# Performance work log

Hardware: AMD Instinct MI355X
Metric: run time of the kernel (lower is better)

Reference implementation:

```python
"""Bidirectional hybrid encoder layer (Hymba-style parallel head groups).

One combined input projection feeds two token mixers that read the same
(post-normalised) residual stream:
  * differential attention (Diff-Transformer) with symmetric ALiBi, 8 heads,
    swept over 128-query blocks;
  * order-2 Hyena gated long convolution with bidirectional implicit filters
    (forward + backward, each of length L = SEQ) applied via FFT.
Both group outputs are normalised, concatenated and mapped by one output
projection, followed by a dense squared-ReLU MLP. DeepNorm post-LN residuals.

Inputs: x (BATCH, SEQ, D_MODEL) float32 plus per-layer parameters stacked on a
leading DEPTH axis. Output: (BATCH, SEQ, D_MODEL).
"""
import math
import jax, jax.numpy as jnp
from jax import lax
import numpy as np

D_MODEL = 2048
BATCH = 8
SEQ = 2048
DEPTH = 1

MIX_WIDTH = D_MODEL
ATTN_WIDTH = MIX_WIDTH // 2
HYENA_WIDTH = MIX_WIDTH - ATTN_WIDTH
N_HEADS = 8
HEAD_DIM = ATTN_WIDTH // N_HEADS // 2
V_HEAD_DIM = 2 * HEAD_DIM
Q_BLOCK = 128
SHORT_CONV = 3
FILTER_EMB = 33
FILTER_HIDDEN = 64
DECAY_FAST = 0.3
DECAY_SLOW = 1.5
DECAY_TARGET = 1e-2
DECAY_SHIFT = 0.0
D_FF = 4 * D_MODEL
ALPHA = (2.0 * DEPTH) ** 0.25
BETA = (8.0 * DEPTH) ** -0.25
EPS = 1e-5
IN_COLS = 3 * ATTN_WIDTH + 3 * HYENA_WIDTH


def layer_norm(x, g, b):
    xf = x.astype(jnp.float32)
    mu = jnp.mean(xf, axis=-1, keepdims=True)
    var = jnp.mean(jnp.square(xf - mu), axis=-1, keepdims=True)
    y = (xf - mu) * lax.rsqrt(var + EPS) * g.astype(jnp.float32) + b.astype(jnp.float32)
    return y.astype(x.dtype)


def rms_norm(x, g):
    xf = x.astype(jnp.float32)
    y = xf * lax.rsqrt(jnp.mean(jnp.square(xf), axis=-1, keepdims=True) + EPS)
    return y * g.astype(jnp.float32)


def alibi_slopes(n_heads):
    return jnp.asarray(np.array([2.0 ** (-8.0 * (h + 1) / n_heads) for h in range(n_heads)], dtype=np.float32))


def diff_attention(q, k, v, lam, slopes):
    B, S = q.shape[0], q.shape[1]
    nb = S // Q_BLOCK
    scale = HEAD_DIM ** -0.5
    qb = jnp.moveaxis(q.reshape(B, nb, Q_BLOCK, N_HEADS, 2, HEAD_DIM), 1, 0)
    starts = jnp.arange(nb, dtype=jnp.int32) * Q_BLOCK
    key_pos = jnp.arange(S, dtype=jnp.int32)

    def block(args):
        q_i, start = args
        s = jnp.einsum("bqhcd,bkhcd->bhcqk", q_i, k, preferred_element_type=jnp.float32) * scale
        q_pos = start + jnp.arange(Q_BLOCK, dtype=jnp.int32)
        dist = jnp.abs(q_pos[:, None] - key_pos[None, :]).astype(jnp.float32)
        s = s - slopes[None, :, None, None, None] * dist[None, None, None]
        p = jax.nn.softmax(s, axis=-1)
        a = p[:, :, 0] - lam * p[:, :, 1]
        return jnp.einsum("bhqk,bkhe->bqhe", a.astype(v.dtype), v, preferred_element_type=jnp.float32)

    o = lax.map(block, (qb, starts))
    return jnp.moveaxis(o, 0, 1).reshape(B, S, N_HEADS, V_HEAD_DIM)


def hyena_filters(L, w1, b1, freq, w2, b2, w3):
    f32 = jnp.float32
    t = jnp.linspace(0.0, 1.0, L, dtype=f32)[:, None]
    bands = (FILTER_EMB - 1) // 2
    w = 2.0 * math.pi * jnp.arange(L, dtype=f32)[:, None] / L
    f = jnp.linspace(1e-4, bands - 1, bands, dtype=f32)[None, :]
    z = jnp.concatenate([t, jnp.cos(f * w), -jnp.sin(f * w)], axis=-1)
    fr = freq.astype(f32)
    h = jnp.sin(fr * (z @ w1.astype(f32) + b1.astype(f32)))
    h = jnp.sin(fr * (h @ w2.astype(f32) + b2.astype(f32)))
    h = h @ w3.astype(f32)
    max_decay = math.log(DECAY_TARGET) / DECAY_FAST
    min_decay = math.log(DECAY_TARGET) / DECAY_SLOW
    deltas = jnp.linspace(min_decay, max_decay, HYENA_WIDTH, dtype=f32)
    decay = jnp.exp(-t * jnp.abs(deltas)[None, :])
    h = h * (jnp.tile(decay, (1, 2)) + DECAY_SHIFT)
    return h[:, :HYENA_WIDTH], h[:, HYENA_WIDTH:]


def hyena_mixer(u, conv_w, conv_b, w1, b1, freq, w2, b2, w3, d_skip):
    L = u.shape[1]
    pad = SHORT_CONV // 2
    up = jnp.pad(u, ((0, 0), (pad, pad), (0, 0)))
    z = conv_b
    for j in range(SHORT_CONV):
        z = z + up[:, j:j + L] * conv_w[j]
    x1, x2, v = jnp.split(z, 3, axis=-1)
    hf, hb = hyena_filters(L, w1, b1, freq, w2, b2, w3)
    kern = jnp.concatenate([hf, jnp.zeros((1, HYENA_WIDTH), jnp.float32), hb[1:][::-1]], axis=0)
    n = 2 * L
    vg = (v * x2).astype(jnp.float32)
    y = jnp.fft.irfft(jnp.fft.rfft(vg, n=n, axis=1) * jnp.fft.rfft(kern, n=n, axis=0)[None], n=n, axis=1)[:, :L]
    y = y + vg * d_skip.astype(jnp.float32)
    return y * x1.astype(jnp.float32)


def setup_inputs(seed: int = 0) -> dict:
    key = jax.random.key(seed)
    ks = jax.random.split(key, 26)
    nrm = lambda k, s: jax.random.normal(k, s, dtype=jnp.float32)
    col_scale = np.ones((IN_COLS,), dtype=np.float32)
    col_scale[2 * ATTN_WIDTH:3 * ATTN_WIDTH] = BETA
    col_scale[3 * ATTN_WIDTH + 2 * HYENA_WIDTH:] = BETA
    return {
        "x": nrm(ks[0], (BATCH, SEQ, D_MODEL)),
        "w_in": nrm(ks[1], (DEPTH, D_MODEL, IN_COLS)) * (D_MODEL ** -0.5) * jnp.asarray(col_scale),
        "lambda_q1": nrm(ks[2], (DEPTH, HEAD_DIM)) * 0.1,
        "lambda_k1": nrm(ks[3], (DEPTH, HEAD_DIM)) * 0.1,
        "lambda_q2": nrm(ks[4], (DEPTH, HEAD_DIM)) * 0.1,
        "lambda_k2": nrm(ks[5], (DEPTH, HEAD_DIM)) * 0.1,
        "subln_g": 1.0 + 0.02 * nrm(ks[6], (DEPTH, V_HEAD_DIM)),
        "conv_w": nrm(ks[7], (DEPTH, SHORT_CONV, 3 * HYENA_WIDTH)) * (SHORT_CONV ** -0.5),
        "conv_b": 0.02 * nrm(ks[8], (DEPTH, 3 * HYENA_WIDTH)),
        "filt_w1": nrm(ks[9], (DEPTH, FILTER_EMB, FILTER_HIDDEN)) * (FILTER_EMB ** -0.5),
        "filt_b1": 0.1 * nrm(ks[10], (DEPTH, FILTER_HIDDEN)),
        "filt_freq": 1.0 + 0.01 * nrm(ks[11], (DEPTH, FILTER_HIDDEN)),
        "filt_w2": nrm(ks[12], (DEPTH, FILTER_HIDDEN, FILTER_HIDDEN)) * (FILTER_HIDDEN ** -0.5),
        "filt_b2": 0.1 * nrm(ks[13], (DEPTH, FILTER_HIDDEN)),
        "filt_w3": nrm(ks[14], (DEPTH, FILTER_HIDDEN, 2 * HYENA_WIDTH)) * (FILTER_HIDDEN ** -0.5) * 0.1,
        "hyena_skip": nrm(ks[15], (DEPTH, HYENA_WIDTH)),
        "hyena_gain": 1.0 + 0.02 * nrm(ks[16], (DEPTH, HYENA_WIDTH)),
        "w_out": nrm(ks[17], (DEPTH, MIX_WIDTH, D_MODEL)) * (MIX_WIDTH ** -0.5) * BETA,
        "ln1_g": 1.0 + 0.02 * nrm(ks[18], (DEPTH, D_MODEL)),
        "ln1_b": 0.02 * nrm(ks[19], (DEPTH, D_MODEL)),
        "w_ff1": nrm(ks[20], (DEPTH, D_MODEL, D_FF)) * (D_MODEL ** -0.5) * BETA,
        "w_ff2": nrm(ks[21], (DEPTH, D_FF, D_MODEL)) * (D_FF ** -0.5) * BETA,
        "ln2_g": 1.0 + 0.02 * nrm(ks[22], (DEPTH, D_MODEL)),
        "ln2_b": 0.02 * nrm(ks[23], (DEPTH, D_MODEL)),
    }


def reference(x, w_in, lambda_q1, lambda_k1, lambda_q2, lambda_k2, subln_g, conv_w, conv_b,
              filt_w1, filt_b1, filt_freq, filt_w2, filt_b2, filt_w3, hyena_skip, hyena_gain,
              w_out, ln1_g, ln1_b, w_ff1, w_ff2, ln2_g, ln2_b):
    B, S, _ = x.shape
    A = ATTN_WIDTH
    slopes = alibi_slopes(N_HEADS)
    for l in range(DEPTH):
        lam_init = 0.8 - 0.6 * math.exp(-0.3 * l)
        proj = jnp.einsum("bsd,dn->bsn", x, w_in[l])
        q = proj[..., :A].reshape(B, S, N_HEADS, 2, HEAD_DIM)
        k = proj[..., A:2 * A].reshape(B, S, N_HEADS, 2, HEAD_DIM)
        v = proj[..., 2 * A:3 * A].reshape(B, S, N_HEADS, V_HEAD_DIM)
        lam = (jnp.exp(jnp.sum(lambda_q1[l].astype(jnp.float32) * lambda_k1[l].astype(jnp.float32)))
               - jnp.exp(jnp.sum(lambda_q2[l].astype(jnp.float32) * lambda_k2[l].astype(jnp.float32)))
               + lam_init)
        att = diff_attention(q, k, v, lam, slopes)
        att = (rms_norm(att, subln_g[l]) * (1.0 - lam_init)).reshape(B, S, A).astype(x.dtype)
        hy = hyena_mixer(proj[..., 3 * A:], conv_w[l], conv_b[l], filt_w1[l], filt_b1[l], filt_freq[l],
                         filt_w2[l], filt_b2[l], filt_w3[l], hyena_skip[l])
        hy = rms_norm(hy, hyena_gain[l]).astype(x.dtype)
        mix = jnp.einsum("bsm,md->bsd", jnp.concatenate([att, hy], axis=-1), w_out[l])
        x = layer_norm(ALPHA * x + mix, ln1_g[l], ln1_b[l])
        h = jnp.square(jax.nn.relu(jnp.einsum("bsd,df->bsf", x, w_ff1[l])))
        x = layer_norm(ALPHA * x + jnp.einsum("bsf,fd->bsd", h, w_ff2[l]), ln2_g[l], ln2_b[l])
    return x
```

## Files before the change

### kernel.hip

```cpp
#include <hip/hip_runtime.h>
#include <hip/hip_cooperative_groups.h>
#include <cstdio>
#include <cstdint>
namespace cg = cooperative_groups;
namespace pg8 {
#define PG8_LAS __attribute__((address_space(3)))
typedef unsigned short bf16_t;
typedef short bf16x8 __attribute__((ext_vector_type(8)));
typedef float f32x4 __attribute__((ext_vector_type(4)));
typedef unsigned u32x4 __attribute__((ext_vector_type(4)));
constexpr int BM = 256, BK = 64, HALF = 128, HTB = HALF * BK * 2  , STAGE_BYTES = 8 * HTB, NXCD = 8, WGM = 8;

__host__ __device__ __forceinline__ int lds_byte(int r, int c) { const int st = (r >> 4) * 2 + (c >> 5), rr = r & 15, cc = c & 31, ob = rr * 64 + cc * 2; return st * 1024 + (ob ^ (((ob >> 9) & 1) << 5)); }
__host__ __device__ __forceinline__ void stage_rc(int b, int& R, int& C) { const int st = b / 1024, sb = b % 1024, swz = sb ^ (((sb >> 9) & 1) << 5); R = (st >> 1) * 16 + swz / 64; C = (st & 1) * 32 + (swz % 64) / 2; }
__host__ __device__ __forceinline__ int perm32(int rho) { const int n = rho >> 4, i = rho & 15; return 8 * (i >> 2) + 4 * n + (i & 3); }

struct Unit { int pm, pn; };
struct Gemm { const bf16_t* A; const bf16_t* Bt; int M, N, K; };

struct StaticOrder {
    int nM, nN, nwg, G, c;
    __host__ __device__ void init(int M, int N, int G_, int c_) { nM = M / BM; nN = N / BM; nwg = nM * nN; G = G_; c = c_; }
    __host__ __device__ bool next(int i, Unit& u) const {
        const long L = (long)i * G + c; if (L >= nwg) return false;
// ... 32 lines not shown
    const float* base; float* out; int ldc; float alpha;
    __device__ __forceinline__ void operator()(const f32x4 (&acc)[2][2][4][2], const Unit& u, int wr, int wc, int fr, int fq) const {
        const int col0 = u.pn * BM + wc * 32 + 4 * fq;
#pragma unroll
        for (int ai = 0; ai < 2; ++ai)
#pragma unroll
            for (int m = 0; m < 4; ++m) { const size_t off = (size_t)(u.pm * BM + ai * HALF + wr * 64 + m * 16 + fr) * ldc + col0;
#pragma unroll
                for (int bj = 0; bj < 2; ++bj)
#pragma unroll
                    for (int n = 0; n < 2; ++n) { const f32x4 bs = *(const f32x4*)(base + off + bj * HALF + n * 16); const f32x4 o = bs * alpha + acc[ai][bj][m][n]; *(f32x4*)(out + off + bj * HALF + n * 16) = o; }
                asm volatile("" ::: "memory"); }
    }
};
template <class Epi, class Sched, bool ALIGN_EPI = false, bool SP2 = false>
__device__ __forceinline__ void gemm_phase(PG8_LAS unsigned char* lds, const Gemm g, const Sched& S, const Epi& E) {
    const int tid = threadIdx.x, wid = __builtin_amdgcn_readfirstlane(tid >> 6), lane = tid & 63, wr = wid >> 2, wc = wid & 3, fr = lane & 15, fq = lane >> 4;
    const int K = g.K, nt = K / BK;
    unsigned voffA[2], voffB[2];
#pragma unroll
    for (int i = 0; i < 2; ++i) { int R, C; stage_rc(tid * 16 + i * 8192, R, C); const int Rb = Epi::PERM ? ((R & ~31) + perm32(R & 31)) : R;
        voffA[i] = (unsigned)(R * K + C) * 2u; voffB[i] = (unsigned)(Rb * K + C) * 2u; }
    const size_t kstep = (size_t)(BK * 2);
    const size_t hstep = (size_t)HALF * K * 2;
    const size_t tstep = 2 * hstep;
    const unsigned ldsw = (unsigned)wid * 1024u;
    const int aoff = lds_byte(wr * 64 + fr, fq * 8), boff = lds_byte(wc * 32 + fr, fq * 8);
#define PG8_SA(b, h) (((b) * 2 + (h)) * HTB)
#define PG8_SB(b, h) ((4 + (b) * 2 + (h)) * HTB)
#define PG8_STAGE(bufoff, gbase, voff) do { _Pragma("unroll") for (int _i = 0; _i < 2; ++_i) \
        __builtin_amdgcn_global_load_lds((const unsigned*)((const char*)(gbase) + (voff)[_i]), (PG8_LAS unsigned*)(lds + (bufoff) + ldsw + _i * 8192), 16, 0, 0); } while (0)
#define PG8_LDA(dst, b, h) do { _Pragma("unroll") for (int m = 0; m < 4; ++m) _Pragma("unroll") for (int k = 0; k < 2; ++k) dst[m][k] = *(const PG8_LAS bf16x8*)(lds + PG8_SA(b, h) + aoff + m * 2048 + k * 1024); } while (0)
#define PG8_LDB(dst, b, h) do { _Pragma("unroll") for (int n = 0; n < 2; ++n) _Pragma("unroll") for (int k = 0; k < 2; ++k) dst[n][k] = *(const PG8_LAS bf16x8*)(lds + PG8_SB(b, h) + boff + n * 2048 + k * 1024); } while (0)
#define PG8_MMA(ai, bj, At, Bt) do { __builtin_amdgcn_s_setprio(1); _Pragma("unroll") for (int m = 0; m < 4; ++m) _Pragma("unroll") for (int n = 0; n < 2; ++n) _Pragma("unroll") for (int k = 0; k < 2; ++k) \
        acc[ai][bj][m][n] = __builtin_amdgcn_mfma_f32_16x16x32_bf16(Bt[n][k], At[m][k], acc[ai][bj][m][n], 0, 0, 0); __builtin_amdgcn_s_setprio(0); } while (0)
#define PG8_WAIT_V(n) asm volatile("s_waitcnt vmcnt(" #n ")" ::: "memory")
#define PG8_WAIT_L(n) asm volatile("s_waitcnt lgkmcnt(" #n ")" ::: "memory")
#define PG8_BAR __builtin_amdgcn_s_barrier()
#define PG8_SCHED __builtin_amdgcn_sched_barrier(0)
    Unit cur, nxt; int ui = 0;
    if (!S.next(0, cur)) return;
    f32x4 acc[2][2][4][2];
#pragma unroll
    for (int a = 0; a < 2; ++a)
#pragma unroll
        for (int b = 0; b < 2; ++b)
#pragma unroll
            for (int m = 0; m < 4; ++m)
#pragma unroll
                for (int n = 0; n < 2; ++n) acc[a][b][m][n] = (f32x4){0.f, 0.f, 0.f, 0.f};
    bf16x8 At[4][2], B0[2][2], B1[2][2];
    const char* cA = (const char*)g.A + (size_t)cur.pm * tstep; const char* cB = (const char*)g.Bt + (size_t)cur.pn * tstep;
    S.a_ready(cur);
    if constexpr (SP2) {
        PG8_STAGE(PG8_SB(0, 0), cB, voffB); PG8_STAGE(PG8_SB(0, 1), cB + hstep, voffB); PG8_STAGE(PG8_SA(0, 0), cA, voffA); PG8_STAGE(PG8_SA(0, 1), cA + hstep, voffA);
        if (wr == 1) PG8_BAR;
        PG8_WAIT_V(2); PG8_BAR;
        PG8_STAGE(PG8_SB(1, 0), cB + kstep, voffB); PG8_STAGE(PG8_SA(1, 0), cA + kstep, voffA); PG8_STAGE(PG8_SB(1, 1), cB + hstep + kstep, voffB);
        PG8_WAIT_V(6); PG8_BAR;
    } else {
        PG8_STAGE(PG8_SB(0, 0), cB, voffB); PG8_STAGE(PG8_SA(0, 0), cA, voffA); PG8_STAGE(PG8_SB(0, 1), cB + hstep, voffB); PG8_STAGE(PG8_SA(0, 1), cA + hstep, voffA);
        if (wr == 1) PG8_BAR;
        PG8_WAIT_V(4); PG8_BAR;
        PG8_STAGE(PG8_SB(1, 0), cB + kstep, voffB); PG8_STAGE(PG8_SA(1, 0), cA + kstep, voffA); PG8_STAGE(PG8_SB(1, 1), cB + hstep + kstep, voffB);
        PG8_WAIT_V(6); PG8_BAR;
    }
    for (;;) {
        const bool has_next = S.next(ui + 1, nxt);
        const char* nA = has_next ? (const char*)g.A + (size_t)nxt.pm * tstep : cA; const char* nB = has_next ? (const char*)g.Bt + (size_t)nxt.pn * tstep : cB;
        for (int t = 0; t < nt; t += 2) {
            const bool last = (t == nt - 2);
            const char* a1 = cA + (size_t)(t + 1) * kstep;
            const char* a2 = last ? nA : cA + (size_t)(t + 2) * kstep; const char* b2 = last ? nB : cB + (size_t)(t + 2) * kstep;
            const char* a3 = a2 + kstep; const char* b3 = b2 + kstep;
            if (last && has_next) S.a_ready(nxt);
            if constexpr (SP2) {
            PG8_LDB(B0, 0, 0); PG8_LDB(B1, 0, 1); PG8_SCHED; PG8_LDA(At, 0, 0); PG8_STAGE(PG8_SA(1, 1), a1 + hstep, voffA);
            PG8_WAIT_V(8); PG8_WAIT_L(0); PG8_BAR; PG8_MMA(0, 0, At, B0); PG8_MMA(0, 1, At, B1); PG8_BAR; PG8_SCHED;
            PG8_LDA(At, 0, 1); PG8_STAGE(PG8_SB(0, 0), b2, voffB); PG8_STAGE(PG8_SB(0, 1), b2 + hstep, voffB); PG8_STAGE(PG8_SA(0, 0), a2, voffA);
            PG8_WAIT_V(8); PG8_WAIT_L(0); PG8_BAR; PG8_MMA(1, 0, At, B0); PG8_MMA(1, 1, At, B1); PG8_BAR; PG8_SCHED;
            PG8_LDB(B0, 1, 0); PG8_LDB(B1, 1, 1); PG8_SCHED; PG8_LDA(At, 1, 0); PG8_STAGE(PG8_SA(0, 1), a2 + hstep, voffA);
            PG8_WAIT_V(8); PG8_WAIT_L(0); PG8_BAR; PG8_MMA(0, 0, At, B0); PG8_MMA(0, 1, At, B1); PG8_BAR; PG8_SCHED;
            PG8_LDA(At, 1, 1); PG8_STAGE(PG8_SB(1, 0), b3, voffB); PG8_STAGE(PG8_SB(1, 1), b3 + hstep, voffB); PG8_STAGE(PG8_SA(1, 0), a3, voffA);
            PG8_WAIT_V(8); PG8_WAIT_L(0); PG8_BAR; PG8_MMA(1, 0, At, B0); PG8_MMA(1, 1, At, B1); PG8_BAR; PG8_SCHED;
            } else {
            PG8_LDB(B0, 0, 0); PG8_SCHED; PG8_LDA(At, 0, 0); PG8_STAGE(PG8_SA(1, 1), a1 + hstep, voffA);
            PG8_WAIT_L(8); PG8_BAR; PG8_WAIT_L(0); PG8_MMA(0, 0, At, B0); PG8_BAR; PG8_SCHED;
            PG8_LDB(B1, 0, 1); PG8_STAGE(PG8_SB(0, 0), b2, voffB);
            PG8_BAR; PG8_WAIT_L(0); PG8_MMA(0, 1, At, B1); PG8_BAR;
            PG8_LDA(At, 0, 1); PG8_STAGE(PG8_SA(0, 0), a2, voffA);
            PG8_BAR; PG8_WAIT_L(0); PG8_MMA(1, 0, At, B0); PG8_BAR; PG8_SCHED;
            PG8_STAGE(PG8_SB(0, 1), b2 + hstep, voffB);
            PG8_WAIT_V(6); PG8_BAR; PG8_MMA(1, 1, At, B1); PG8_BAR;
            PG8_LDB(B0, 1, 0); PG8_SCHED; PG8_LDA(At, 1, 0); PG8_STAGE(PG8_SA(0, 1), a2 + hstep, voffA);
            PG8_WAIT_L(8); PG8_BAR; PG8_WAIT_L(0); PG8_MMA(0, 0, At, B0); PG8_BAR; PG8_SCHED;
            PG8_LDB(B1, 1, 1); PG8_STAGE(PG8_SB(1, 0), b3, voffB);
            PG8_BAR; PG8_WAIT_L(0); PG8_MMA(0, 1, At, B1); PG8_BAR;
            PG8_LDA(At, 1, 1); PG8_STAGE(PG8_SA(1, 0), a3, voffA);
            PG8_BAR; PG8_WAIT_L(0); PG8_MMA(1, 0, At, B0); PG8_BAR; PG8_SCHED;
            PG8_STAGE(PG8_SB(1, 1), b3 + hstep, voffB);
            PG8_WAIT_V(6); PG8_BAR; PG8_MMA(1, 1, At, B1); PG8_BAR;
            }
        }
        if constexpr (ALIGN_EPI) { if (wr == 0) PG8_BAR; }
        if constexpr (!Epi::AFTER_DRAIN) { E(acc, cur, wr, wc, fr, fq); S.done(cur); }
        if (!has_next) break;
#pragma unroll
        for (int a = 0; a < 2; ++a)
#pragma unroll
            for (int b = 0; b < 2; ++b)
#pragma unroll
                for (int m = 0; m < 4; ++m)
#pragma unroll
                    for (int n = 0; n < 2; ++n) acc[a][b][m][n] = (f32x4){0.f, 0.f, 0.f, 0.f};
        cur = nxt; cA = nA; cB = nB; ++ui;
        if constexpr (ALIGN_EPI) { if (wr == 1) PG8_BAR; }
    }
    PG8_WAIT_V(0);
    if constexpr (!ALIGN_EPI) { if (wr == 0) PG8_BAR; }
    PG8_BAR;
    if constexpr (Epi::AFTER_DRAIN) { E.fused(acc, cur, wr, wc, fr, fq, lds, wid, lane); S.done(cur); }
#undef PG8_SA
#undef PG8_SB
#undef PG8_STAGE
#undef PG8_LDA
#undef PG8_LDB
#undef PG8_MMA
#undef PG8_WAIT_V
#undef PG8_WAIT_L
#undef PG8_BAR
#undef PG8_SCHED
}
}
#define LAS __attribute__((address_space(3)))
typedef pg8::bf16_t bf16;
typedef unsigned u32x4 __attribute__((ext_vector_type(4)));
typedef unsigned u32x2 __attribute__((ext_vector_type(2)));
typedef float f32x4 __attribute__((ext_vector_type(4)));
typedef float f32x16 __attribute__((ext_vector_type(16)));
typedef short bf16x8 __attribute__((ext_vector_type(8)));
typedef short s16x4 __attribute__((ext_vector_type(4)));
constexpr int NWAVES = 8, NTHR = 512;
constexpr int DM = 2048, BATCH = 8, SEQ = 2048, M = BATCH * SEQ, INC = 6144, DFF = 8192, NCH = 1024;
constexpr float ALPHA = 1.189207115002721f;
constexpr float LN_EPS = 1e-5f, LOG2E = 1.4426950408889634f, QSCALE = 0.125f * LOG2E;
constexpr size_t MiB = 1u << 20;
constexpr size_t WS_WIN = 1 * MiB, WS_WOUT = 25 * MiB, WS_WFF1 = 33 * MiB, WS_WFF2 = 65 * MiB;
constexpr size_t WS_XB = 97 * MiB;
constexpr size_t WS_PROJ = 161 * MiB;
constexpr size_t WS_X1B = 353 * MiB;
constexpr size_t WS_YT = 353 * MiB, WS_VGT = 417 * MiB, WS_X1T = 449 * MiB, WS_FILT = 481 * MiB;
constexpr size_t WS_H = 97 * MiB;
constexpr size_t WS_END = 489 * MiB;
constexpr int LDS_BYTES = 131072;

__device__ __forceinline__ unsigned pk2(float lo, float hi) { return pg8::cvt_pk_bf16(lo, hi); }
__device__ __forceinline__ unsigned short f2bf(float f) { unsigned u = __builtin_bit_cast(unsigned, f); return (unsigned short)((u + 0x7fffu + ((u >> 16) & 1u)) >> 16); }
__device__ __forceinline__ float bflo(unsigned w) { return __uint_as_float(w << 16); }
__device__ __forceinline__ float bfhi(unsigned w) { return __uint_as_float(w & 0xffff0000u); }
__device__ __forceinline__ float wave_sum(float v) {
#pragma unroll
    for (int o = 1; o < 64; o <<= 1) v += __shfl_xor(v, o);
    return v;
}
__device__ __forceinline__ float half_swap_max(float v) { auto rr = __builtin_amdgcn_permlane32_swap(__float_as_uint(v), __float_as_uint(v), false, false); return fmaxf(__uint_as_float(rr[0]), __uint_as_float(rr[1])); }
__device__ __forceinline__ float half_swap_sum(float v) { auto rr = __builtin_amdgcn_permlane32_swap(__float_as_uint(v), __float_as_uint(v), false, false); return __uint_as_float(rr[0]) + __uint_as_float(rr[1]); }

struct Frame {
    LAS unsigned char* lds;
    int tid, lane, wave, vcu, G;
    const float *x, *w_in, *lq1, *lk1, *lq2, *lk2, *subg, *conv_w, *conv_b, *fw1, *fb1, *ffreq, *fw2, *fb2, *fw3, *hskip, *hgain, *w_out, *ln1g, *ln1b, *w_ff1, *w_ff2, *ln2g, *ln2b;
    float* out;
    bf16 *WinT, *WoutT, *Wff1T, *Wff2T, *xb, *mix, *proj, *x1b, *yT, *vgT, *x1T, *filt, *hbuf;
};

__device__ __forceinline__ void p0_transpose_item(const float* W, int K, int N, bf16* WT, LAS float* scr, int item, int lane) {
    const int nblk = N / 32, kb = item / nblk, nb = item % nblk, k0 = 64 * kb, n0 = 32 * nb;
#pragma unroll 8
    for (int i = 0; i < 32; ++i) { const int kk = 2 * i + (lane >> 5); scr[kk * 33 + (lane & 31)] = W[(size_t)(k0 + kk) * N + n0 + (lane & 31)]; }
    asm volatile("s_waitcnt lgkmcnt(0)" ::: "memory");
    const int c = lane & 7;
#pragma unroll
    for (int j = 0; j < 4; ++j) { const int n = (lane >> 3) + 8 * j; const LAS float* s = scr + (8 * c) * 33 + n;
        u32x4 o; o.x = pk2(s[0 * 33], s[1 * 33]); o.y = pk2(s[2 * 33], s[3 * 33]); o.z = pk2(s[4 * 33], s[5 * 33]); o.w = pk2(s[6 * 33], s[7 * 33]);
        *(u32x4*)(WT + (size_t)(n0 + n) * K + k0 + 8 * c) = o; }
    asm volatile("s_waitcnt lgkmcnt(0)" ::: "memory");
}
__device__ __forceinline__ void filter_item(Frame& F, int it) {
    LAS float* zs = (LAS float*)F.lds; LAS float* h1s = zs + 16 * 33; LAS float* h2s = h1s + 16 * 64;
    const int tid = F.tid, l0 = it * 16;
    for (int idx = tid; idx < 16 * 33; idx += NTHR) { const int r = idx / 33, e = idx - r * 33, l = l0 + r; float val;
        if (e == 0) val = (float)l / 2047.0f;
        else { const int j = (e - 1) & 15; const float f = 1e-4f + (float)j * ((15.0f - 1e-4f) / 15.0f); const float w = (6.283185307179586f * (float)l) / 2048.0f; const float a = f * w; val = (e <= 16) ? __cosf(a) : -__sinf(a); }
        zs[idx] = val; }
    __syncthreads();
    for (int idx = tid; idx < 1024; idx += NTHR) { const int r = idx >> 6, o = idx & 63; float a = F.fb1[o];
        for (int e = 0; e < 33; ++e) a += zs[r * 33 + e] * F.fw1[e * 64 + o];
        h1s[idx] = __sinf(F.ffreq[o] * a); }
    __syncthreads();
    for (int idx = tid; idx < 1024; idx += NTHR) { const int r = idx >> 6, o = idx & 63; float a = F.fb2[o];
        for (int e = 0; e < 64; ++e) a += h1s[r * 64 + e] * F.fw2[e * 64 + o];
        h2s[idx] = __sinf(F.ffreq[o] * a); }
    __syncthreads();
    const int n0 = tid * 4;
    f32x4 acc[16];
#pragma unroll
    for (int r = 0; r < 16; ++r) acc[r] = (f32x4){0.f, 0.f, 0.f, 0.f};
    for (int k = 0; k < 64; k += 4) {
        const f32x4 w0 = *(const f32x4*)(F.fw3 + (size_t)(k + 0) * 2048 + n0), w1 = *(const f32x4*)(F.fw3 + (size_t)(k + 1) * 2048 + n0),
                    w2 = *(const f32x4*)(F.fw3 + (size_t)(k + 2) * 2048 + n0), w3 = *(const f32x4*)(F.fw3 + (size_t)(k + 3) * 2048 + n0);
#pragma unroll
        for (int r = 0; r < 16; ++r) { const f32x4 hv = *(const LAS f32x4*)(h2s + r * 64 + k); acc[r] += w0 * hv.x + w1 * hv.y + w2 * hv.z + w3 * hv.w; }
    }
    const int ch0 = n0 & 1023; const bool fwd = n0 < 1024;
    const float DMIN = -3.0701134573253945f, DMAX = -15.350567286626972f;
#pragma unroll
    for (int e = 0; e < 4; ++e) { const int ch = ch0 + e; const float ad = fabsf(DMIN + (float)ch * ((DMAX - DMIN) / 1023.0f)); bf16* dst = F.filt + (size_t)ch * 4096;
#pragma unroll
        for (int r = 0; r < 16; ++r) { const int l = l0 + r; const float tl = (float)l / 2047.0f; const float val = acc[r][e] * __expf(-tl * ad);
            if (fwd) dst[2048 - l] = f2bf(val); else if (l >= 1) dst[2048 + l] = f2bf(val); }
        if (it == 0 && fwd) dst[0] = 0; }
    __syncthreads();
}
__device__ __forceinline__ void h1_item(Frame& F, int item) {
    const int cblk = item & 15, sblk = (item >> 4) & 31, b = item >> 9;
    const int tid = F.tid, s_l = tid >> 3, cg8 = tid & 7;
    const int s = sblk * 64 + s_l, c = cblk * 64 + cg8 * 8;
    const bf16* row = F.proj + ((size_t)(b * SEQ + s)) * INC + 3072 + c;
    float z[3][8];
#pragma unroll
    for (int a = 0; a < 3; ++a) { const bf16* p = row + a * 1024;
        u32x4 um = (u32x4){0u, 0u, 0u, 0u}, up = (u32x4){0u, 0u, 0u, 0u}; const u32x4 u0 = *(const u32x4*)p;
        if (s > 0) um = *(const u32x4*)(p - INC);
        if (s < SEQ - 1) up = *(const u32x4*)(p + INC);
        const float* cw = F.conv_w + a * 1024 + c; const float* cb = F.conv_b + a * 1024 + c;
#pragma unroll
        for (int e2 = 0; e2 < 4; ++e2) {
            const float m0 = bflo(um[e2]), m1 = bfhi(um[e2]), c0 = bflo(u0[e2]), c1 = bfhi(u0[e2]), p0 = bflo(up[e2]), p1 = bfhi(up[e2]);
            z[a][2 * e2]     = cb[2 * e2]     + m0 * cw[2 * e2]     + c0 * cw[3072 + 2 * e2]     + p0 * cw[6144 + 2 * e2];
            z[a][2 * e2 + 1] = cb[2 * e2 + 1] + m1 * cw[2 * e2 + 1] + c1 * cw[3072 + 2 * e2 + 1] + p1 * cw[6144 + 2 * e2 + 1]; } }
    LAS unsigned short* tv = (LAS unsigned short*)F.lds; LAS unsigned short* tx = tv + 64 * 66;
#pragma unroll
    for (int e = 0; e < 8; ++e) { tv[(cg8 * 8 + e) * 66 + s_l] = f2bf(z[2][e] * z[1][e]); tx[(cg8 * 8 + e) * 66 + s_l] = f2bf(z[0][e]); }
    __syncthreads();
    { const int c_l = tid >> 3, chunk = tid & 7;
      const LAS unsigned* pv = (const LAS unsigned*)(F.lds + c_l * 132 + chunk * 16); const LAS unsigned* px = (const LAS unsigned*)(F.lds + 64 * 132 + c_l * 132 + chunk * 16);
      u32x4 ov, ox; ov.x = pv[0]; ov.y = pv[1]; ov.z = pv[2]; ov.w = pv[3]; ox.x = px[0]; ox.y = px[1]; ox.z = px[2]; ox.w = px[3];
      const size_t go = ((size_t)((cblk * 64 + c_l) * 8 + b)) * 2048 + sblk * 64 + chunk * 8;
      *(u32x4*)(F.vgT + go) = ov; *(u32x4*)(F.x1T + go) = ox; }
    __syncthreads();
}
namespace att {
constexpr int KOFF = 0, VOFF = 32768, QOFF = 65536;
__device__ __forceinline__ int toff(int row, int ch) { return 256 * row + 16 * (ch ^ (((row & 3) << 2) | ((row >> 2) & 3))); }
#define MFMA32(a, b, c) __builtin_amdgcn_mfma_f32_32x32x16_bf16((a), (b), (c), 0, 0, 0)
__device__ __forceinline__ void glds16(const void* gsrc, unsigned lds_dst) { unsigned keep;
    asm volatile("s_mov_b32 %0, m0\n\ts_mov_b32 m0, %2\n\ts_nop 0\n\tglobal_load_lds_dwordx4 %1, off\n\ts_mov_b32 m0, %0" : "=&s"(keep) : "v"(gsrc), "s"(lds_dst) : "memory"); }
__device__ __forceinline__ float a_add(float a, float b) { float r; asm("v_add_f32_e32 %0, %1, %2" : "=v"(r) : "v"(a), "v"(b)); return r; }
__device__ __forceinline__ float a_sub(float a, float b) { float r; asm("v_sub_f32_e32 %0, %1, %2" : "=v"(r) : "v"(a), "v"(b)); return r; }
__device__ __forceinline__ float a_max3(float a, float b, float c) { float r; asm("v_max3_f32 %0, %1, %2, %3" : "=v"(r) : "v"(a), "v"(b), "v"(c)); return r; }
__device__ __forceinline__ float a_bias(float nsl2, float t, float negm) { float r; asm("v_fma_f32 %0, %1, |%2|, %3" : "=v"(r) : "v"(nsl2), "v"(t), "v"(negm)); return r; }
typedef float f32x2_t __attribute__((ext_vector_type(2))); typedef __bf16 bf16x2_t __attribute__((ext_vector_type(2)));
__device__ __forceinline__ unsigned cvtpk_m(float lo, float hi) { f32x2_t v = {lo, hi}; bf16x2_t b = __builtin_convertvector(v, bf16x2_t); return __builtin_bit_cast(unsigned, b); }
template <int K> __device__ __forceinline__ float a_subk(float b) { float r; asm("v_subrev_f32_e32 %0, %1, %2" : "=v"(r) : "n"(__builtin_bit_cast(int, (float)K)), "v"(b)); return r; }
#define ATT_WAIT_BAR(N) asm volatile("s_waitcnt vmcnt(" #N ") lgkmcnt(0)\n\ts_barrier" ::: "memory")
__device__ __forceinline__ s16x4 vtr(const LAS unsigned char* p) { return __builtin_bit_cast(s16x4, __builtin_amdgcn_ds_read_tr16_b64_v4i16((LAS s16x4*)p)); }

__device__ __forceinline__ void attn_unit(LAS unsigned char* lds, const bf16* proj, bf16* mix, int b, int h, int qb, float lam, const float* subg) {
    const int tid = threadIdx.x, lane = tid & 63, r32 = lane & 31, hi = lane >> 5;
    const int wid = __builtin_amdgcn_readfirstlane(tid >> 6);
    const int c = wid >> 2, qi = wid & 3; const bool grpB = (wid >= 4);
    const size_t rowbase = (size_t)b * SEQ;
    const int qpos = qb * 128 + qi * 32 + r32;
    constexpr int NT = SEQ / 64, SLOT = 32768, VO = 16384;
    bf16x8 qf[4];
    { const bf16* qg = proj + (rowbase + qpos) * INC + h * 128 + c * 64 + hi * 8;
#pragma unroll
      for (int d0 = 0; d0 < 4; ++d0) qf[d0] = *(const bf16x8*)(qg + d0 * 16); }
    const bf16* kvg = proj + rowbase * INC + 1024 + h * 128;
    size_t goff[2];
#pragma unroll
    for (int j = 0; j < 2; ++j) { const int row = 8 * wid + 4 * j + (lane >> 4); const int sw = ((lane >> 4) << 2) | ((2 * wid + j) & 3); goff[j] = (size_t)row * INC + 8 * ((lane & 15) ^ sw); }
    const unsigned lds0 = (unsigned)(uintptr_t)lds;
#define ATT_STAGE(t_, slot_) do { const int tt_ = (t_) < NT ? (t_) : NT - 1; const bf16* kt_ = kvg + (size_t)tt_ * 64 * INC; _Pragma("unroll") for (int j_ = 0; j_ < 2; ++j_) { \
        const unsigned d_ = (unsigned)__builtin_amdgcn_readfirstlane((int)(lds0 + (unsigned)((slot_) * SLOT + 256 * (8 * wid + 4 * j_)))); \
        glds16(kt_ + goff[j_], d_); glds16(kt_ + goff[j_] + 1024, d_ + VO); } } while (0)
    ATT_STAGE(0, 0); ATT_STAGE(1, 1);
    asm volatile("s_waitcnt vmcnt(0)" ::: "memory");
    __syncthreads();
    if (grpB) ATT_WAIT_BAR(0);
    const float sl2 = exp2f(-(float)(h + 1)) * LOG2E;
    const int swr = ((r32 & 3) << 2) | ((r32 >> 2) & 3);
    const LAS unsigned char* kbase = lds + 256 * r32;
    const int i16 = lane & 15, g1 = (lane >> 4) & 1;
    int vaddr[4][2];
#pragma unroll
    for (int db = 0; db < 4; ++db)
#pragma unroll
        for (int sec = 0; sec < 2; ++sec) { const int swv = ((i16 >> 2) << 2) | (hi + 2 * sec); const int ch = 4 * db + 2 * g1 + ((i16 & 3) >> 1);
            vaddr[db][sec] = VO + 256 * (4 * hi + (i16 >> 2) + 8 * sec) + 16 * (ch ^ swv) + 8 * (i16 & 1); }
    f32x16 o[4];
#pragma unroll
    for (int db = 0; db < 4; ++db)
#pragma unroll
        for (int i = 0; i < 16; ++i) o[db][i] = 0.f;
    float mref = 0.f, lsum = 0.f;
    int s0 = 0, s1 = 1, s2 = 2;
// ... 27 lines not shown
            mref += delta;
#pragma unroll
            for (int i = 0; i < 16; ++i) { p[0][i] = a_sub(p[0][i], delta); p[1][i] = a_sub(p[1][i], delta); }
            if (t != 0) { const float f = __builtin_amdgcn_exp2f(-delta); lsum *= f;
#pragma unroll
                for (int db = 0; db < 4; ++db) o[db] = o[db] * f; }
        }
        { float sa = 0.f, sb = 0.f;
#pragma unroll
          for (int i = 0; i < 16; ++i) { p[0][i] = __builtin_amdgcn_exp2f(p[0][i]); p[1][i] = __builtin_amdgcn_exp2f(p[1][i]); }
          asm volatile("s_nop 0" : "+v"(p[0]), "+v"(p[1]));
#pragma unroll
          for (int i = 0; i < 16; ++i) { sa = a_add(sa, p[0][i]); sb = a_add(sb, p[1][i]); }
          lsum = a_add(lsum, a_add(sa, sb)); }
        bf16x8 pfr[4];
#pragma unroll
        for (int kh = 0; kh < 2; ++kh)
#pragma unroll
            for (int sp = 0; sp < 2; ++sp) { u32x4 w; w.x = cvtpk_m(p[kh][8 * sp + 0], p[kh][8 * sp + 1]); w.y = cvtpk_m(p[kh][8 * sp + 2], p[kh][8 * sp + 3]); w.z = cvtpk_m(p[kh][8 * sp + 4], p[kh][8 * sp + 5]); w.w = cvtpk_m(p[kh][8 * sp + 6], p[kh][8 * sp + 7]);
                pfr[2 * kh + sp] = __builtin_bit_cast(bf16x8, w); }
        ATT_WAIT_BAR(4);
        if (!grpB) ATT_STAGE(t + 2, s2);
#pragma unroll
        for (int db = 0; db < 4; ++db)
#pragma unroll
            for (int s = 0; s < 4; ++s) { const LAS unsigned char* vb = lds + s0 * SLOT + 4096 * s;
                const s16x4 lo = vtr(vb + vaddr[db][0]), hi4 = vtr(vb + vaddr[db][1]);
                const bf16x8 vf = (bf16x8){lo[0], lo[1], lo[2], lo[3], hi4[0], hi4[1], hi4[2], hi4[3]};
                o[db] = MFMA32(vf, pfr[s], o[db]); }
        ATT_WAIT_BAR(4);
        { const int tmp = s0; s0 = s1; s1 = s2; s2 = tmp; }
    }
    if (!grpB) ATT_WAIT_BAR(0);
    asm volatile("s_waitcnt vmcnt(0)" ::: "memory");
    __syncthreads();
    const float lt = half_swap_sum(lsum);
    LAS float* xch = (LAS float*)(lds + qi * 16384) + lane;
    if (c == 1) { const float inv = lam / lt;
#pragma unroll
        for (int db = 0; db < 4; ++db)
#pragma unroll
            for (int i = 0; i < 16; ++i) xch[(db * 16 + i) * 64] = o[db][i] * inv; }
    __syncthreads();
    if (c == 0) {
        const float inv = 1.0f / lt; float ss = 0.f;
#pragma unroll
        for (int db = 0; db < 4; ++db)
#pragma unroll
            for (int i = 0; i < 16; ++i) { const float v = o[db][i] * inv - xch[(db * 16 + i) * 64]; o[db][i] = v; ss += v * v; }
        ss = half_swap_sum(ss);
        const float rstd = (1.0f / sqrtf(ss * (1.0f / 128.0f) + LN_EPS)) * 0.8f;
        bf16* orow = mix + (rowbase + qpos) * DM + h * 128;
#pragma unroll
        for (int db = 0; db < 4; ++db)
#pragma unroll
            for (int g = 0; g < 4; ++g) { const int d = 32 * db + 8 * g + 4 * hi; const f32x4 gg = *(const f32x4*)(subg + d);
                u32x2 w; w.x = pk2(o[db][4 * g] * rstd * gg.x, o[db][4 * g + 1] * rstd * gg.y); w.y = pk2(o[db][4 * g + 2] * rstd * gg.z, o[db][4 * g + 3] * rstd * gg.w);
                *(u32x2*)(orow + d) = w; }
    }
    __syncthreads();
}
#undef ATT_STAGE
}

namespace hy {
constexpr int CPS = 8224, VGO = 8 * CPS, VGS = 4112, RSTG = VGO + 8 * VGS;
#define MFMA16(a, b, c) __builtin_amdgcn_mfma_f32_16x16x32_bf16((a), (b), (c), 0, 0, 0)
__device__ __forceinline__ void conv_unit(LAS unsigned char* lds, int c, const bf16* filt, const bf16* vgT, const bf16* x1T, bf16* yT, const float* dskip) {
    const int tid = threadIdx.x, lane = tid & 63; const int wid = __builtin_amdgcn_readfirstlane(tid >> 6);
    *(LAS u32x4*)(lds + RSTG + tid * 16) = *(const u32x4*)(filt + (size_t)c * 4096 + tid * 8);
#pragma unroll
    for (int k = 0; k < 4; ++k) { const int id = tid + 512 * k, bb = id >> 8, ch = id & 255; *(LAS u32x4*)(lds + VGO + bb * VGS + ch * 16) = *(const u32x4*)(vgT + ((size_t)(c * 8 + bb)) * 2048 + ch * 8); }
    __syncthreads();
    { const LAS unsigned short* R = (const LAS unsigned short*)(lds + RSTG);
      for (int id = tid; id < 8 * 513; id += NTHR) { const int sh = id / 513, m = id - sh * 513; const int n0 = 8 * m - sh; unsigned w[4];
#pragma unroll
          for (int jj = 0; jj < 4; ++jj) { const int na = n0 + 2 * jj, nb = na + 1; const unsigned lo = (na >= 0 && na < 4096) ? (unsigned)R[na] : 0u; const unsigned hi = (nb >= 0 && nb < 4096) ? (unsigned)R[nb] : 0u; w[jj] = lo | (hi << 16); }
          *(LAS u32x4*)(lds + sh * CPS + m * 16) = (u32x4){w[0], w[1], w[2], w[3]}; } }
    __syncthreads();
    const int i = lane & 15, kq = lane >> 4;
    f32x4 acc[16];
#pragma unroll
    for (int a = 0; a < 16; ++a) acc[a] = (f32x4){0.f, 0.f, 0.f, 0.f};
    const LAS unsigned char* abase = lds + (i & 7) * CPS + 16 * (256 - 32 * wid - (i >> 3) + kq - 30);
    const LAS unsigned char* bbase = lds + VGO + (i & 7) * VGS + 16 * kq;
    for (int sc = 0; sc < 4; ++sc) {
        bf16x8 bfr[16];
#pragma unroll
        for (int ci = 0; ci < 16; ++ci) bfr[ci] = *(const LAS bf16x8*)(bbase + 64 * (16 * sc + ci));
        const LAS unsigned char* ab = abase + 1024 * sc;
#pragma unroll
        for (int vv = 0; vv < 46; ++vv) {
            const bf16x8 af = *(const LAS bf16x8*)(ab + 32 * vv);
#pragma unroll
            for (int ci = 0; ci < 16; ++ci) { const int ai = 2 * ci - (vv - 15); if (ai >= 0 && ai < 16) acc[ai] = MFMA16(af, bfr[ci], acc[ai]); }
        }
    }
    if (i < 8) {
        const float dsk = dskip[c];
#pragma unroll
        for (int ai = 0; ai < 16; ++ai) { const int t = 16 * (16 * wid + ai) + 4 * kq;
            const u32x2 vg = *(const LAS u32x2*)(lds + VGO + i * VGS + 2 * t); const u32x2 x1 = *(const u32x2*)(x1T + ((size_t)(c * 8 + i)) * 2048 + t);
            const float y0 = (acc[ai][0] + bflo(vg.x) * dsk) * bflo(x1.x), y1 = (acc[ai][1] + bfhi(vg.x) * dsk) * bfhi(x1.x), y2 = (acc[ai][2] + bflo(vg.y) * dsk) * bflo(x1.y), y3 = (acc[ai][3] + bfhi(vg.y) * dsk) * bfhi(x1.y);
            u32x2 w; w.x = pk2(y0, y1); w.y = pk2(y2, y3); *(u32x2*)(yT + ((size_t)(c * 8 + i)) * 2048 + t) = w; }
    }
    __syncthreads();
}
}

__device__ __forceinline__ void h3_item(Frame& F, int item) {
    constexpr int RS = 2064;
    const int b = item >> 6, t0 = (item & 63) * 32, tid = F.tid;
#pragma unroll
    for (int k = 0; k < 8; ++k) { const int id = tid + 512 * k, c = id >> 2, chunk = id & 3;
        const u32x4 v = *(const u32x4*)(F.yT + ((size_t)(c * 8 + b)) * 2048 + t0 + chunk * 8);
        LAS unsigned char* base = F.lds + (chunk * 8) * RS + c * 2;
        *(LAS unsigned short*)(base + 0 * RS) = (unsigned short)(v.x & 0xffffu); *(LAS unsigned short*)(base + 1 * RS) = (unsigned short)(v.x >> 16);
        *(LAS unsigned short*)(base + 2 * RS) = (unsigned short)(v.y & 0xffffu); *(LAS unsigned short*)(base + 3 * RS) = (unsigned short)(v.y >> 16);
        *(LAS unsigned short*)(base + 4 * RS) = (unsigned short)(v.z & 0xffffu); *(LAS unsigned short*)(base + 5 * RS) = (unsigned short)(v.z >> 16);
        *(LAS unsigned short*)(base + 6 * RS) = (unsigned short)(v.w & 0xffffu); *(LAS unsigned short*)(base + 7 * RS) = (unsigned short)(v.w >> 16); }
    __syncthreads();
    const int t_l = tid >> 4, cgp = tid & 15;
    u32x4 d[8]; float ss = 0.f;
#pragma unroll
    for (int k = 0; k < 8; ++k) { d[k] = *(const LAS u32x4*)(F.lds + t_l * RS + (16 * k + cgp) * 16);
#pragma unroll
        for (int e = 0; e < 4; ++e) { const float a = bflo(d[k][e]), bq = bfhi(d[k][e]); ss += a * a + bq * bq; } }
    ss += __shfl_xor(ss, 1); ss += __shfl_xor(ss, 2); ss += __shfl_xor(ss, 4); ss += __shfl_xor(ss, 8);
    const float rstd = 1.0f / sqrtf(ss * (1.0f / 1024.0f) + LN_EPS);
    bf16* orow = F.mix + ((size_t)(b * SEQ + t0 + t_l)) * DM + 1024;
#pragma unroll
    for (int k = 0; k < 8; ++k) { const int c0 = (16 * k + cgp) * 8; const f32x4 g0 = *(const f32x4*)(F.hgain + c0), g1 = *(const f32x4*)(F.hgain + c0 + 4);
        u32x4 w; w.x = pk2(bflo(d[k].x) * rstd * g0.x, bfhi(d[k].x) * rstd * g0.y); w.y = pk2(bflo(d[k].y) * rstd * g0.z, bfhi(d[k].y) * rstd * g0.w);
        w.z = pk2(bflo(d[k].z) * rstd * g1.x, bfhi(d[k].z) * rstd * g1.y); w.w = pk2(bflo(d[k].w) * rstd * g1.z, bfhi(d[k].w) * rstd * g1.w);
        *(u32x4*)(orow + c0) = w; }
    __syncthreads();
}
__device__ __forceinline__ void ln_rows(Frame& F, float* buf, const float* g, const float* bt, bf16* ob) {
    const int gw = blockIdx.x * NWAVES + F.wave, NGW = F.G * NWAVES;
    for (int m = gw; m < M; m += NGW) {
        f32x4* row = (f32x4*)(buf + (size_t)m * DM) + F.lane;
        f32x4 v[8]; float s = 0.f;
#pragma unroll
        for (int j = 0; j < 8; ++j) { v[j] = row[64 * j]; s += (v[j].x + v[j].y) + (v[j].z + v[j].w); }
        const float mean = wave_sum(s) * (1.0f / DM); float s2 = 0.f;
#pragma unroll
        for (int j = 0; j < 8; ++j) { v[j] = v[j] - mean; s2 += (v[j].x * v[j].x + v[j].y * v[j].y) + (v[j].z * v[j].z + v[j].w * v[j].w); }
        const float rstd = 1.0f / sqrtf(wave_sum(s2) * (1.0f / DM) + LN_EPS);
#pragma unroll
        for (int j = 0; j < 8; ++j) { const f32x4 gg = ((const f32x4*)g)[F.lane + 64 * j], bb = ((const f32x4*)bt)[F.lane + 64 * j]; const f32x4 y = v[j] * rstd * gg + bb; row[64 * j] = y;
            if (ob) { u32x2 w; w.x = pk2(y.x, y.y); w.y = pk2(y.z, y.w); *((u32x2*)(ob + (size_t)m * DM) + F.lane + 64 * j) = w; } }
    }
}
struct Args { const float* in[24]; float* out; unsigned char* ws; int ph_lo, ph_hi; };
constexpr int N_PHASES = 10;
__global__ void __launch_bounds__(NTHR, 2) hymba_fwd(Args args) {
    extern __shared__ __attribute__((aligned(16))) unsigned char lds_raw[];
    Frame F;
    F.lds = (LAS unsigned char*)lds_raw;
    F.tid = threadIdx.x; F.lane = F.tid & 63; F.wave = __builtin_amdgcn_readfirstlane(F.tid >> 6);
    F.G = gridDim.x; { const int bx = blockIdx.x; F.vcu = (F.G % 8 == 0) ? (bx % 8) * (F.G / 8) + bx / 8 : bx; }
    unsigned char* ws = args.ws;
    F.x = args.in[0]; F.w_in = args.in[1]; F.lq1 = args.in[2]; F.lk1 = args.in[3]; F.lq2 = args.in[4]; F.lk2 = args.in[5]; F.subg = args.in[6]; F.conv_w = args.in[7]; F.conv_b = args.in[8];
    F.fw1 = args.in[9]; F.fb1 = args.in[10]; F.ffreq = args.in[11]; F.fw2 = args.in[12]; F.fb2 = args.in[13]; F.fw3 = args.in[14]; F.hskip = args.in[15]; F.hgain = args.in[16];
    F.w_out = args.in[17]; F.ln1g = args.in[18]; F.ln1b = args.in[19]; F.w_ff1 = args.in[20]; F.w_ff2 = args.in[21]; F.ln2g = args.in[22]; F.ln2b = args.in[23]; F.out = args.out;
    F.WinT = (bf16*)(ws + WS_WIN); F.WoutT = (bf16*)(ws + WS_WOUT); F.Wff1T = (bf16*)(ws + WS_WFF1); F.Wff2T = (bf16*)(ws + WS_WFF2);
    F.xb = (bf16*)(ws + WS_XB); F.mix = (bf16*)(ws + WS_XB); F.proj = (bf16*)(ws + WS_PROJ); F.x1b = (bf16*)(ws + WS_X1B); F.yT = (bf16*)(ws + WS_YT);
    F.vgT = (bf16*)(ws + WS_VGT); F.x1T = (bf16*)(ws + WS_X1T); F.filt = (bf16*)(ws + WS_FILT); F.hbuf = (bf16*)(ws + WS_H);
    const int lo = args.ph_lo, hi = args.ph_hi;
#ifndef PHMASK
#define PHMASK 0x3ff
#endif
#define IN(k) ((((PHMASK) >> (k)) & 1) && lo <= (k) && (k) < hi)
#ifndef REPMASK
#define REPMASK 0
#endif
#define REP(k) for (int rep_ = 0; rep_ < ((((REPMASK) >> (k)) & 1) ? 2 : 1); ++rep_)
#define SEAM(k) do { if (IN(k) && IN((k) + 1)) cg::this_grid().sync(); } while (0)

    if (IN(0)) REP(0) {
        { LAS float* scr = (LAS float*)(F.lds + F.wave * 8704);
          const int gw = F.vcu * NWAVES + F.wave, NGW = F.G * NWAVES;
          constexpr int I_IN = (DM / 64) * (INC / 32), I_OUT = (DM / 64) * (DM / 32), I_F1 = (DM / 64) * (DFF / 32), I_F2 = (DFF / 64) * (DM / 32);
          for (int it = gw; it < I_IN + I_OUT + I_F1 + I_F2; it += NGW) { int r = it;
              if (r < I_IN) { p0_transpose_item(F.w_in, DM, INC, F.WinT, scr, r, F.lane); continue; } r -= I_IN;
              if (r < I_OUT) { p0_transpose_item(F.w_out, DM, DM, F.WoutT, scr, r, F.lane); continue; } r -= I_OUT;
              if (r < I_F1) { p0_transpose_item(F.w_ff1, DM, DFF, F.Wff1T, scr, r, F.lane); continue; } r -= I_F1;
              p0_transpose_item(F.w_ff2, DFF, DM, F.Wff2T, scr, r, F.lane); } }
        __syncthreads();
        for (int it = blockIdx.x; it < SEQ / 16; it += F.G) filter_item(F, it);
        { const size_t nchunk = (size_t)M * DM / 8; const f32x4* x4 = (const f32x4*)F.x; u32x4* xo = (u32x4*)F.xb;
          for (size_t ch = (size_t)blockIdx.x * NTHR + F.tid; ch < nchunk; ch += (size_t)F.G * NTHR) { const f32x4 a = x4[2 * ch], b = x4[2 * ch + 1]; u32x4 o; o.x = pk2(a.x, a.y); o.y = pk2(a.z, a.w); o.z = pk2(b.x, b.y); o.w = pk2(b.z, b.w); xo[ch] = o; } }
    }
    SEAM(0);
    if (IN(1)) REP(1) {
        pg8::Gemm g{F.xb, F.WinT, M, INC, DM}; pg8::StaticOrder S; S.init(M, INC, F.G, (int)blockIdx.x);
        pg8::EpiBf16<0> E{F.proj, INC, 1024, QSCALE};
        pg8::gemm_phase<pg8::EpiBf16<0>, pg8::StaticOrder, true, true>(F.lds, g, S, E);
    }
    SEAM(1);
    if (IN(2)) REP(2) { for (int it = blockIdx.x; it < 4096; it += F.G) h1_item(F, it); }
    SEAM(2);
    if (IN(3)) REP(3) {
        float sa = F.lq1[F.lane] * F.lk1[F.lane], sb = F.lq2[F.lane] * F.lk2[F.lane]; sa = wave_sum(sa); sb = wave_sum(sb);
        const float lam = __expf(sa) - __expf(sb) + 0.2f;
#ifndef REP_ATT
#define REP_ATT 1
#endif
#ifndef REP_HY
#define REP_HY 1
#endif
#ifndef NO_ATT
        for (int ra_ = 0; ra_ < REP_ATT; ++ra_) for (int u = F.vcu; u < 1024; u += F.G) att::attn_unit(F.lds, F.proj, F.mix, u >> 7, (u >> 4) & 7, u & 15, lam, F.subg);
#endif
#ifndef NO_HY
        for (int rh_ = 0; rh_ < REP_HY; ++rh_) for (int c = F.vcu; c < NCH; c += F.G) hy::conv_unit(F.lds, c, F.filt, F.vgT, F.x1T, F.yT, F.hskip);
#endif
    }
    SEAM(3);
    if (IN(4)) REP(4) { for (int it = blockIdx.x; it < 512; it += F.G) h3_item(F, it); }
    SEAM(4);
    if (IN(5)) REP(5) {
        pg8::Gemm g{F.mix, F.WoutT, M, DM, DM}; pg8::StaticOrder S; S.init(M, DM, F.G, (int)blockIdx.x);
        pg8::EpiResF32 E{F.x, F.out, DM, ALPHA};
        pg8::gemm_phase<pg8::EpiResF32, pg8::StaticOrder, true, true>(F.lds, g, S, E);
    }
    SEAM(5);
    if (IN(6)) ln_rows(F, F.out, F.ln1g, F.ln1b, F.x1b);
    SEAM(6);
    if (IN(7)) REP(7) {
        pg8::Gemm g{F.x1b, F.Wff1T, M, DFF, DM}; pg8::StaticOrder S; S.init(M, DFF, F.G, (int)blockIdx.x);
        pg8::EpiBf16<2> E{F.hbuf, DFF, 0, 1.f};
        pg8::gemm_phase<pg8::EpiBf16<2>, pg8::StaticOrder, true, true>(F.lds, g, S, E);
    }
    SEAM(7);
    if (IN(8)) {
        pg8::Gemm g{F.hbuf, F.Wff2T, M, DM, DFF}; pg8::StaticOrder S; S.init(M, DM, F.G, (int)blockIdx.x);
        pg8::EpiResF32 E{F.out, F.out, DM, ALPHA};
        pg8::gemm_phase<pg8::EpiResF32, pg8::StaticOrder, true, true>(F.lds, g, S, E);
    }
    SEAM(8);
    if (IN(9)) ln_rows(F, F.out, F.ln2g, F.ln2b, nullptr);
#undef IN
#undef SEAM
}

#ifndef MK_N_LAUNCHES
#define MK_N_LAUNCHES 1
#endif
extern "C" void kernel_launch(void* const* d_in, const int* in_sizes, int n_in, void* d_out, int out_size, void* d_ws, size_t ws_size, hipStream_t stream) {
    static int grid = 0;
    if (grid == 0) {
        if (n_in != 24 || in_sizes[0] != M * DM || out_size != M * DM || ws_size < WS_END) { fprintf(stderr, "kernel_launch: unexpected problem shape (n_in %d, in0 %d, out %d, ws %zu); nothing launched\n", n_in, n_in > 0 ? in_sizes[0] : -1, out_size, ws_size); grid = -1; return; }
        int dev = 0, cus = 0, per_cu = 0;
        if (hipGetDevice(&dev) != hipSuccess || hipDeviceGetAttribute(&cus, hipDeviceAttributeMultiprocessorCount, dev) != hipSuccess) { grid = -1; return; }
        if (hipFuncSetAttribute((const void*)hymba_fwd, hipFuncAttributeMaxDynamicSharedMemorySize, LDS_BYTES) != hipSuccess) { fprintf(stderr, "kernel_launch: hipFuncSetAttribute failed\n"); grid = -1; return; }
        if (hipOccupancyMaxActiveBlocksPerMultiprocessor(&per_cu, (const void*)hymba_fwd, NTHR, LDS_BYTES) != hipSuccess || per_cu < 1) { fprintf(stderr, "kernel_launch: occupancy query says %d blocks per CU\n", per_cu); per_cu = 1; }
        (void)hipGetLastError();
        grid = cus * per_cu;
    }
    if (grid < 0) return;
    Args a{};
    for (int i = 0; i < 24; ++i) a.in[i] = (const float*)d_in[i];
    a.out = (float*)d_out; a.ws = (unsigned char*)d_ws;
#if MK_N_LAUNCHES == 1
    a.ph_lo = 0; a.ph_hi = N_PHASES;
    void* kargs[] = {&a};
    const hipError_t e = hipLaunchCooperativeKernel((const void*)hymba_fwd, dim3(grid), dim3(NTHR), kargs, LDS_BYTES, stream);
    if (e != hipSuccess) fprintf(stderr, "kernel_launch: cooperative launch failed: %s (grid %d)\n", hipGetErrorString(e), grid);
#else
    for (int p = 0; p < N_PHASES; ++p) { a.ph_lo = p; a.ph_hi = p + 1; hipLaunchKernelGGL(hymba_fwd, dim3(grid), dim3(NTHR), LDS_BYTES, stream, a); }
#endif
}
```

Measured before the change: 2.297 ms.

## Replace cooperative grid syncs with hierarchical per-XCD atomic barrier

Adds a two-level grid barrier: blocks first arrive on a counter for their own XCD, and the last arrival in each XCD signals a top-level counter. All phase seams except the first now use this barrier instead of cg::this_grid().sync(). The aim is to cut cross-die atomic traffic and barrier latency across the nine seams. In exchange it needs an extra memset of the control region every launch, adds spin timeouts, and the release/acquire fences and generation counting must be correct to keep memory visibility across phases.

After: 2.137 ms. 7.0% less time.

```diff
diff --git a/kernel.hip b/kernel.hip
--- a/kernel.hip
+++ b/kernel.hip
@@ -208,7 +208,8 @@
 constexpr size_t WS_YT = 353 * MiB, WS_VGT = 417 * MiB, WS_X1T = 449 * MiB, WS_FILT = 481 * MiB;
 constexpr size_t WS_H = 97 * MiB;
 constexpr size_t WS_END = 489 * MiB;
-constexpr int LDS_BYTES = 131072;
+constexpr size_t WS_CTL = 0, CTL_ZERO_BYTES = 65536;
+constexpr int LDS_STAGE_BYTES = 131072, LDS_BYTES = LDS_STAGE_BYTES + 256;
 
 __device__ __forceinline__ unsigned pk2(float lo, float hi) { return pg8::cvt_pk_bf16(lo, hi); }
 __device__ __forceinline__ unsigned short f2bf(float f) { unsigned u = __builtin_bit_cast(unsigned, f); return (unsigned short)((u + 0x7fffu + ((u >> 16) & 1u)) >> 16); }
@@ -542,6 +543,74 @@
             if (ob) { u32x2 w; w.x = pk2(y.x, y.y); w.y = pk2(y.z, y.w); *((u32x2*)(ob + (size_t)m * DM) + F.lane + 64 * j) = w; } }
     }
 }
+#define XB_TMO      128
+#define XB_XCNT(j)  (256  + 64 * (j))
+#define XB_XSUB(j)  (1280 + 64 * (j))
+#define XB_XGEN(j)  (2304 + 64 * (j))
+#define XB_TOP      3328
+#define XB_TOPGEN   3392
+#define XCD_BAR_WORDS 3456
+#define XB_SPIN_CAP (1u << 18)
+
+__device__ __forceinline__ unsigned xb_ld(unsigned* p)              { return __hip_atomic_load(p, __ATOMIC_RELAXED, __HIP_MEMORY_SCOPE_AGENT); }
+__device__ __forceinline__ unsigned xb_add(unsigned* p, unsigned v) { return __hip_atomic_fetch_add(p, v, __ATOMIC_RELAXED, __HIP_MEMORY_SCOPE_AGENT); }
+__device__ __forceinline__ unsigned xb_xcc_id() { return (unsigned)__builtin_amdgcn_s_getreg((3 << 11) | 20) & 0xFu; }
+#define XB_SPIN(cond, bar) do { unsigned _sp = 0; while (cond) { __builtin_amdgcn_s_sleep(1); \
+    if ((++_sp & 255u) == 0u) { if (xb_ld(&(bar)[XB_TMO])) break; if (_sp > XB_SPIN_CAP) { atomicAdd(&(bar)[XB_TMO], 1u); break; } } } } while (0)
+
+struct XcdBarrier {
+    unsigned* bar; unsigned x;
+    volatile LAS unsigned* st;
+};
+
+__device__ __forceinline__ XcdBarrier xcd_barrier_post(unsigned* bar, volatile LAS unsigned* st) {
+    XcdBarrier b; b.bar = bar; b.x = xb_xcc_id(); b.st = st;
+    if (threadIdx.x == 0) (void)xb_add(&bar[XB_XCNT(b.x)], 1u);
+    return b;
+}
+__device__ __forceinline__ void xcd_barrier_complete(unsigned* bar, unsigned x, unsigned& nloc, unsigned& nx) {
+    const unsigned G = gridDim.x * gridDim.y * gridDim.z;
+    unsigned sum, cnt, mine, sp = 0u;
+    for (;;) {
+        sum = 0u; cnt = 0u; mine = 0u;
+#pragma unroll
+        for (unsigned j = 0; j < 16; ++j) { const unsigned c = xb_ld(&bar[XB_XCNT(j)]); sum += c; cnt += (c > 0u) ? 1u : 0u; mine = (j == x) ? c : mine; }
+        if (sum == G) break;
+        __builtin_amdgcn_s_sleep(1);
+        if ((++sp & 255u) == 0u) { if (xb_ld(&bar[XB_TMO])) break; if (sp > XB_SPIN_CAP) { atomicAdd(&bar[XB_TMO], 1u); break; } }
+    }
+    nloc = mine > 0u ? mine : 1u; nx = cnt > 0u ? cnt : 1u;
+}
+
+__device__ __forceinline__ void xcd_barrier(const XcdBarrier& b) {
+    asm volatile("s_waitcnt vmcnt(0)" ::: "memory");
+    __syncthreads();
+    if (threadIdx.x == 0) {
+        unsigned* bar = b.bar;
+        __builtin_amdgcn_s_waitcnt(0);
+        unsigned nloc = b.st[0], nx = b.st[1];
+        if (nloc == 0u) { xcd_barrier_complete(bar, b.x, nloc, nx); b.st[0] = nloc; b.st[1] = nx; }
+        const unsigned old = xb_add(&bar[XB_XSUB(b.x)], 1u);
+        const unsigned gen = old / nloc;
+        if (old + 1u == (gen + 1u) * nloc) {
+            __builtin_amdgcn_fence(__ATOMIC_RELEASE, "agent");
+            asm volatile("s_waitcnt vmcnt(0)" ::: "memory");
+            const unsigned og = xb_add(&bar[XB_TOP], 1u);
+            const unsigned tg = og / nx;
+            if (og + 1u == (tg + 1u) * nx) xb_add(&bar[XB_TOPGEN], 1u);
+            else XB_SPIN(xb_ld(&bar[XB_TOPGEN]) == tg, bar);
+            __builtin_amdgcn_fence(__ATOMIC_ACQUIRE, "agent");
+            xb_add(&bar[XB_XGEN(b.x)], 1u);
+            asm volatile("s_waitcnt vmcnt(0)" ::: "memory");
+        } else {
+            XB_SPIN(xb_ld(&bar[XB_XGEN(b.x)]) == gen, bar);
+            __builtin_amdgcn_fence(__ATOMIC_ACQUIRE, "agent");
+            asm volatile("s_waitcnt vmcnt(0)" ::: "memory");
+        }
+    }
+    __syncthreads();
+}
+
 struct Args { const float* in[24]; float* out; unsigned char* ws; int ph_lo, ph_hi; };
 constexpr int N_PHASES = 10;
 __global__ void __launch_bounds__(NTHR, 2) hymba_fwd(Args args) {
@@ -558,6 +627,9 @@
     F.xb = (bf16*)(ws + WS_XB); F.mix = (bf16*)(ws + WS_XB); F.proj = (bf16*)(ws + WS_PROJ); F.x1b = (bf16*)(ws + WS_X1B); F.yT = (bf16*)(ws + WS_YT);
     F.vgT = (bf16*)(ws + WS_VGT); F.x1T = (bf16*)(ws + WS_X1T); F.filt = (bf16*)(ws + WS_FILT); F.hbuf = (bf16*)(ws + WS_H);
     const int lo = args.ph_lo, hi = args.ph_hi;
+    if (F.tid < 64) ((LAS unsigned*)(F.lds + LDS_STAGE_BYTES))[F.tid] = 0u;
+    __syncthreads();
+    XcdBarrier xbar = xcd_barrier_post((unsigned*)(ws + WS_CTL), (volatile LAS unsigned*)(F.lds + LDS_STAGE_BYTES) + 8);
 #ifndef PHMASK
 #define PHMASK 0x3ff
 #endif
@@ -566,7 +638,7 @@
 #define REPMASK 0
 #endif
 #define REP(k) for (int rep_ = 0; rep_ < ((((REPMASK) >> (k)) & 1) ? 2 : 1); ++rep_)
-#define SEAM(k) do { if (IN(k) && IN((k) + 1)) cg::this_grid().sync(); } while (0)
+#define SEAM(k) do { if (IN(k) && IN((k) + 1)) { if ((k) == 0) cg::this_grid().sync(); else xcd_barrier(xbar); } } while (0)
 
     if (IN(0)) REP(0) {
         { LAS float* scr = (LAS float*)(F.lds + F.wave * 8704);
@@ -630,6 +702,9 @@
         pg8::gemm_phase<pg8::EpiResF32, pg8::StaticOrder, true, true>(F.lds, g, S, E);
     }
     SEAM(8);
+#ifdef EXTRA_SYNCS
+    for (int es_ = 0; es_ < EXTRA_SYNCS; ++es_) cg::this_grid().sync();
+#endif
     if (IN(9)) ln_rows(F, F.out, F.ln2g, F.ln2b, nullptr);
 #undef IN
 #undef SEAM
@@ -650,6 +725,7 @@
         grid = cus * per_cu;
     }
     if (grid < 0) return;
+    if (hipMemsetAsync((char*)d_ws + WS_CTL, 0, CTL_ZERO_BYTES, stream) != hipSuccess) { fprintf(stderr, "kernel_launch: hipMemsetAsync failed\n"); return; }
     Args a{};
     for (int i = 0; i < 24; ++i) a.in[i] = (const float*)d_in[i];
     a.out = (float*)d_out; a.ws = (unsigned char*)d_ws;
```
